# Kernel tuning notes

Measured on AMD Instinct MI355X. Metric: run time of the kernel, lower is better.

## Reference

```python
import math
import jax, jax.numpy as jnp
from jax import lax
import numpy as np

D_MODEL = 1024
BATCH = 8
SEQ = 4096
DEPTH = 2

GRID_W = 64
CTX_LEN = 256
EPS = 1e-6

GLA_HEADS = 4
GLA_DK = D_MODEL // 16
GLA_DV = D_MODEL // 8
GLA_QK = GLA_HEADS * GLA_DK
GLA_V = GLA_HEADS * GLA_DV
GLA_RANK = 16
GLA_TAU = 16.0
GLA_CHUNK = 16

GDN_HEADS = 4
GDN_DK = D_MODEL // 8
GDN_DV = D_MODEL // 8
GDN_QK = GDN_HEADS * GDN_DK
GDN_V = GDN_HEADS * GDN_DV
GDN_CONV_DIM = 2 * GDN_QK + GDN_V
CONV_W = 3
GDN_CHUNK = 64

D_MIX = GLA_V + GDN_V
D_FF = 4 * D_MODEL
PROJ_WIDTHS = (GLA_QK, GLA_QK, GLA_V, GLA_V, GLA_RANK, GDN_CONV_DIM, GDN_V, 2 * GDN_HEADS, 2 * GDN_HEADS)
PROJ_DIM = GLA_QK * 2 + GLA_V * 2 + GLA_RANK + GDN_CONV_DIM + GDN_V + 4 * GDN_HEADS


def rmsnorm(x, g):
    xf = x.astype(jnp.float32)
    y = xf * lax.rsqrt(jnp.mean(xf * xf, axis=-1, keepdims=True) + EPS)
    return (y * g.astype(jnp.float32)).astype(x.dtype)


def l2norm(x):
    return x * lax.rsqrt(jnp.sum(x * x, axis=-1, keepdims=True) + EPS)


def _heads(u, n_heads):
    B, T, _ = u.shape
    return u.reshape(B, T, n_heads, -1).transpose(0, 2, 1, 3)


def short_conv(u, w, rows):
    B, T, C = u.shape
    if rows is not None:
        u = u.reshape(B, rows, GRID_W, C)
    pad = CONV_W // 2
    up = jnp.pad(u, [(0, 0)] * (u.ndim - 2) + [(pad, pad), (0, 0)])
    L = u.shape[-2]
    y = sum(w[i] * up[..., i:i + L, :] for i in range(CONV_W))
    return y.reshape(B, T, C)


def gla_chunked(q, k, v, log_a, S0):
    B, H, T, DK = q.shape
    DV = v.shape[-1]
    C = GLA_CHUNK
    N = T // C
    q = q.reshape(B, H, N, C, DK)
    k = k.reshape(B, H, N, C, DK)
    v = v.reshape(B, H, N, C, DV)
    b = jnp.cumsum(log_a.reshape(B, H, N, C, DK), axis=3)
    b_last = b[:, :, :, -1:, :]
    causal = jnp.tril(jnp.ones((C, C), dtype=bool))[:, :, None]
    diff = b[:, :, :, :, None, :] - b[:, :, :, None, :, :]
    decay = jnp.exp(jnp.where(causal, diff, -jnp.inf))
    scores = jnp.sum(q[:, :, :, :, None, :] * k[:, :, :, None, :, :] * decay, axis=-1)
    intra = jnp.einsum('bhnij,bhnje->bhnie', scores, v)
    dS = jnp.einsum('bhnjd,bhnje->bhnde', k * jnp.exp(b_last - b), v)
    a_chunk = jnp.exp(b_last[:, :, :, 0, :])

    def step(S, inp):
        a_n, dS_n = inp
        return a_n[..., None] * S + dS_n, S

    S_fin, S_prev = lax.scan(step, S0, (jnp.moveaxis(a_chunk, 2, 0), jnp.moveaxis(dS, 2, 0)))
    S_prev = jnp.moveaxis(S_prev, 0, 2)
    inter = jnp.einsum('bhnid,bhnde->bhnie', q * jnp.exp(b), S_prev)
    return (intra + inter).reshape(B, H, T, DV), S_fin


def gdn_chunked(q, k, v, log_alpha, beta, S0):
    B, H, T, DK = q.shape
    DV = v.shape[-1]
    C = GDN_CHUNK
    N = T // C
    q = q.reshape(B, H, N, C, DK)
    k = k.reshape(B, H, N, C, DK)
    v = v.reshape(B, H, N, C, DV)
    beta = beta.reshape(B, H, N, C)
    g = jnp.cumsum(log_alpha.reshape(B, H, N, C), axis=-1)
    g_last = g[..., -1:]
    strict = jnp.tril(jnp.ones((C, C), dtype=bool), -1)
    incl = jnp.tril(jnp.ones((C, C), dtype=bool))
    gdiff = g[..., :, None] - g[..., None, :]
    kk = jnp.einsum('bhnid,bhnjd->bhnij', k, k)
    L = jnp.where(strict, beta[..., :, None] * kk * jnp.exp(jnp.where(strict, gdiff, 0.0)), 0.0)
    A = jnp.eye(C, dtype=L.dtype) + L
    U = lax.linalg.triangular_solve(A, beta[..., None] * v, left_side=True, lower=True, unit_diagonal=True)
    W = lax.linalg.triangular_solve(A, (beta * jnp.exp(g))[..., None] * k, left_side=True, lower=True,
                                    unit_diagonal=True)
    qk = jnp.einsum('bhnid,bhnjd->bhnij', q, k)
    Aqk = jnp.where(incl, qk * jnp.exp(jnp.where(incl, gdiff, 0.0)), 0.0)
    q_dec = q * jnp.exp(g)[..., None]
    k_dec = k * jnp.exp(g_last - g)[..., None]
    a_chunk = jnp.exp(g_last[..., 0])

    def step(S, inp):
        U_n, W_n, Aqk_n, qd_n, kd_n, a_n = inp
        delta = U_n - jnp.einsum('bhcd,bhde->bhce', W_n, S)
        o = jnp.einsum('bhcd,bhde->bhce', qd_n, S) + jnp.einsum('bhij,bhje->bhie', Aqk_n, delta)
        S_new = a_n[..., None, None] * S + jnp.einsum('bhcd,bhce->bhde', kd_n, delta)
        return S_new, o

    xs = tuple(jnp.moveaxis(t, 2, 0) for t in (U, W, Aqk, q_dec, k_dec, a_chunk))
    S_fin, o = lax.scan(step, S0, xs)
    return jnp.moveaxis(o, 0, 2).reshape(B, H, T, DV), S_fin


def prepare_mixers(h, w_in, w_lr, b_lr, conv_w, a_log, dt_bias, rows):
    f32 = jnp.float32
    B, T, _ = h.shape
    p = h @ w_in
    splits = np.cumsum(PROJ_WIDTHS)[:-1].tolist()
    q_a, k_a, v_a, g_a, r_a, qkv_b, g_b, a_b, beta_b = jnp.split(p, splits, axis=-1)
    gla_q = _heads(q_a.astype(f32), GLA_HEADS) * GLA_DK ** -0.5
    gla_k = _heads(k_a.astype(f32), GLA_HEADS)
    gla_v = _heads(v_a.astype(f32), GLA_HEADS)
    lr = jnp.einsum('btr,zrk->zbtk', r_a, w_lr) + b_lr[:, None, None, :]
    gla_log_a = (jax.nn.log_sigmoid(lr.astype(f32)) / GLA_TAU)
    gla_log_a = gla_log_a.reshape(2, B, T, GLA_HEADS, GLA_DK).transpose(0, 1, 3, 2, 4)
    qkv = jax.nn.silu(short_conv(qkv_b, conv_w, rows)).astype(f32)
    q_b, k_b, v_b = jnp.split(qkv, [GDN_QK, 2 * GDN_QK], axis=-1)
    gdn_q = l2norm(_heads(q_b, GDN_HEADS)) * GDN_DK ** -0.5
    gdn_k = l2norm(_heads(k_b, GDN_HEADS))
    gdn_v = _heads(v_b, GDN_HEADS)
    a = a_b.astype(f32).reshape(B, T, 2, GDN_HEADS)
    log_alpha = -jnp.exp(a_log.astype(f32)) * jax.nn.softplus(a + dt_bias.astype(f32))
    gdn_log_alpha = log_alpha.transpose(2, 0, 3, 1)
    gdn_beta = jax.nn.sigmoid(beta_b.astype(f32).reshape(B, T, 2, GDN_HEADS)).transpose(2, 0, 3, 1)
    return dict(gla_q=gla_q, gla_k=gla_k, gla_v=gla_v, gla_log_a=gla_log_a, gla_g=g_a.astype(f32),
                gdn_q=gdn_q, gdn_k=gdn_k, gdn_v=gdn_v, gdn_log_alpha=gdn_log_alpha, gdn_beta=gdn_beta,
                gdn_g=g_b.astype(f32))


def run_mixers(p, init):
    B = p['gla_q'].shape[0]
    if init is None:
        zg = jnp.zeros((B, GLA_HEADS, GLA_DK, GLA_DV), jnp.float32)
        zd = jnp.zeros((B, GDN_HEADS, GDN_DK, GDN_DV), jnp.float32)
        init = (zg, zg, zd, zd)
    o_gla, o_gdn, fin_gla, fin_gdn = 0.0, 0.0, [], []
    for d in range(2):
        f = (lambda u: jnp.flip(u, axis=2)) if d == 1 else (lambda u: u)
        oa, sa = gla_chunked(f(p['gla_q']), f(p['gla_k']), f(p['gla_v']), f(p['gla_log_a'][d]), init[d])
        ob, sb = gdn_chunked(f(p['gdn_q']), f(p['gdn_k']), f(p['gdn_v']), f(p['gdn_log_alpha'][d]),
                             f(p['gdn_beta'][d]), init[2 + d])
        o_gla = o_gla + f(oa)
        o_gdn = o_gdn + f(ob)
        fin_gla.append(sa)
        fin_gdn.append(sb)
    return o_gla, o_gdn, (fin_gla[0], fin_gla[1], fin_gdn[0], fin_gdn[1])


def merge_heads(o_gla, o_gdn, p, gla_norm_g, gdn_norm_g, w_out, dtype):
    B, _, T, _ = o_gla.shape
    ya = rmsnorm(o_gla, gla_norm_g).transpose(0, 2, 1, 3).reshape(B, T, GLA_V) * jax.nn.silu(p['gla_g'])
    yb = rmsnorm(o_gdn, gdn_norm_g).transpose(0, 2, 1, 3).reshape(B, T, GDN_V) * jax.nn.silu(p['gdn_g'])
    return jnp.concatenate([ya, yb], axis=-1).astype(dtype) @ w_out


def sq_relu_mlp(h, w1, w2):
    return jnp.square(jax.nn.relu(h @ w1)) @ w2


def setup_inputs(seed: int = 0) -> dict:
    key = jax.random.key(seed)
    ks = jax.random.split(key, 20)
    f32 = jnp.float32

    def nrm(k, shape, scale):
        return jax.random.normal(k, shape, f32) * scale

    x = nrm(ks[0], (BATCH, SEQ, D_MODEL), 1.0)
    c = nrm(ks[1], (BATCH, D_MODEL), 1.0)
    ctx = nrm(ks[2], (BATCH, CTX_LEN, D_MODEL), 1.0)
    c_ctx = nrm(ks[3], (D_MODEL,), 1.0)
    w_ada = nrm(ks[4], (DEPTH, D_MODEL, 6 * D_MODEL), 0.5 * D_MODEL ** -0.5)
    b_ada = nrm(ks[5], (DEPTH, 6 * D_MODEL), 0.01)
    norm1_g = 1.0 + nrm(ks[6], (DEPTH, D_MODEL), 0.02)
    norm2_g = 1.0 + nrm(ks[7], (DEPTH, D_MODEL), 0.02)
    w_in = nrm(ks[8], (DEPTH, D_MODEL, PROJ_DIM), D_MODEL ** -0.5)
    gla_w_lr = nrm(ks[9], (DEPTH, 2, GLA_RANK, GLA_QK), GLA_RANK ** -0.5)
    gla_b_lr = nrm(ks[10], (DEPTH, 2, GLA_QK), 0.1)
    gdn_conv_w = nrm(ks[11], (DEPTH, CONV_W, GDN_CONV_DIM), CONV_W ** -0.5)
    gdn_a_log = jnp.log(jax.random.uniform(ks[12], (DEPTH, 2, GDN_HEADS), f32, 1.0, 16.0))
    dt = jnp.exp(jax.random.uniform(ks[13], (DEPTH, 2, GDN_HEADS), f32, math.log(1e-3), math.log(1e-1)))
    gdn_dt_bias = dt + jnp.log(-jnp.expm1(-dt))
    gla_norm_g = 1.0 + nrm(ks[14], (DEPTH, GLA_DV), 0.02)
    gdn_norm_g = 1.0 + nrm(ks[15], (DEPTH, GDN_DV), 0.02)
    w_out = nrm(ks[16], (DEPTH, D_MIX, D_MODEL), D_MIX ** -0.5)
    w_ff1 = nrm(ks[17], (DEPTH, D_MODEL, D_FF), D_MODEL ** -0.5)
    w_ff2 = nrm(ks[18], (DEPTH, D_FF, D_MODEL), D_FF ** -0.5)
    final_norm_g = 1.0 + nrm(ks[19], (D_MODEL,), 0.02)
    return {"x": x, "c": c, "ctx": ctx, "c_ctx": c_ctx, "w_ada": w_ada, "b_ada": b_ada,
            "norm1_g": norm1_g, "norm2_g": norm2_g, "w_in": w_in, "gla_w_lr": gla_w_lr,
            "gla_b_lr": gla_b_lr, "gdn_conv_w": gdn_conv_w, "gdn_a_log": gdn_a_log,
            "gdn_dt_bias": gdn_dt_bias, "gla_norm_g": gla_norm_g, "gdn_norm_g": gdn_norm_g,
            "w_out": w_out, "w_ff1": w_ff1, "w_ff2": w_ff2, "final_norm_g": final_norm_g}


def reference(x, c, ctx, c_ctx, w_ada, b_ada, norm1_g, norm2_g, w_in, gla_w_lr, gla_b_lr, gdn_conv_w,
              gdn_a_log, gdn_dt_bias, gla_norm_g, gdn_norm_g, w_out, w_ff1, w_ff2, final_norm_g):
    B, T, _ = x.shape
    rows = T // GRID_W
    xc = ctx
    silu_c = jax.nn.silu(c)
    silu_cc = jax.nn.silu(c_ctx)
    for l in range(DEPTH):
        last = l == DEPTH - 1
        mod_x = (silu_c @ w_ada[l] + b_ada[l])[:, None, :]
        mod_c = silu_cc @ w_ada[l] + b_ada[l]
        sh1x, sc1x, gt1x, sh2x, sc2x, gt2x = jnp.split(mod_x, 6, axis=-1)
        sh1c, sc1c, gt1c, sh2c, sc2c, gt2c = jnp.split(mod_c, 6, axis=-1)
        hx = rmsnorm(x, norm1_g[l]) * (1.0 + sc1x) + sh1x
        hc = rmsnorm(xc, norm1_g[l]) * (1.0 + sc1c) + sh1c
        args = (w_in[l], gla_w_lr[l], gla_b_lr[l], gdn_conv_w[l], gdn_a_log[l], gdn_dt_bias[l])
        p_c = prepare_mixers(hc, *args, None)
# ... rest of the reference not shown
```

## Files before the change

### kernel.hip

```cpp
#ifndef EMU
#include <hip/hip_runtime.h>
#include <hip/hip_cooperative_groups.h>
#include <cstdio>
#include <cstdint>
namespace cg = cooperative_groups;
typedef short bf16x8 __attribute__((ext_vector_type(8)));
typedef short s16x4 __attribute__((ext_vector_type(4)));
typedef float f32x4 __attribute__((ext_vector_type(4)));
typedef float f32x2 __attribute__((ext_vector_type(2)));
typedef unsigned u32x4 __attribute__((ext_vector_type(4)));
typedef unsigned u32x2 __attribute__((ext_vector_type(2)));
#define LAS __attribute__((address_space(3)))
#define DEV __device__ __forceinline__
#define MDEV __device__ __forceinline__
#else
#define LAS
#define DEV static inline __attribute__((always_inline))
#define MDEV inline __attribute__((always_inline))
#endif
typedef unsigned short bf16_t;

#ifndef CFG_BATCH
#define CFG_BATCH 8
#define CFG_SEQ 4096
// ... 382 lines not shown
                    for (int n = 0; n < 2; ++n) acc[a][b][m][n] = (f32x4){0.f, 0.f, 0.f, 0.f};
        cur = nxt; cA = nA; cB = nB; ++ui;
        if (wr == 1) PG8_BAR;
    }
    PG8_WAIT_V(0);
    PG8_BAR;
#undef PG8_SA
#undef PG8_SB
#undef PG8_STAGE
#undef PG8_LDA
#undef PG8_LDB
#undef PG8_MMA
}

struct EpiIn {
    static constexpr bool PERM = true;
    const float* sumsq; const float* shw; unsigned char* ws;
    MDEV void operator()(const f32x4 (&acc)[2][2][4][2], const Unit& u, int wr, int wc, int fr, int fq) const {
        const int pn = u.pn;
        bf16_t* base; int ld, cofs;
        if (pn < 2) { base = (bf16_t*)(ws + T_PGLAQK); ld = 512; cofs = pn * 256; }
        else if (pn < 4) { base = (bf16_t*)(ws + T_PGLAV); ld = 512; cofs = (pn - 2) * 256; }
        else if (pn < 6) { base = (bf16_t*)(ws + T_PG); ld = 1024; cofs = (pn - 4) * 256; }
        else if (pn < 12) { base = (bf16_t*)(ws + T_PGDN); ld = 1536; cofs = (pn - 6) * 256; }
        else if (pn < 14) { base = (bf16_t*)(ws + T_PG); ld = 1024; cofs = 512 + (pn - 12) * 256; }
        else { base = nullptr; ld = 0; cofs = 0; }
        const int lc = wc * 32 + 8 * fq;
        const int r0 = u.pm * BM + wr * 64 + fr;
        const int b9t = mod_of_row(u.pm * BM); const bool uni = b9t == mod_of_row(u.pm * BM + BM - 1);
        float ssv[2][4];
#pragma unroll
        for (int ai = 0; ai < 2; ++ai)
#pragma unroll
            for (int m = 0; m < 4; ++m) ssv[ai][m] = sumsq[r0 + ai * HALF + m * 16];
        f32x4 bv[2][2];
        { const float* sh = shw + (size_t)b9t * NP + pn * BM + lc;
#pragma unroll
          for (int bj = 0; bj < 2; ++bj) { bv[bj][0] = *(const f32x4*)(sh + bj * HALF); bv[bj][1] = *(const f32x4*)(sh + bj * HALF + 4); } }
#pragma unroll
        for (int ai = 0; ai < 2; ++ai)
#pragma unroll
            for (int m = 0; m < 4; ++m) {
                const int row = r0 + ai * HALF + m * 16;
                const float rstd = frsq(ssv[ai][m] * (1.0f / D) + EPSN);
                if (!uni) { const float* sh = shw + (size_t)mod_of_row(row) * NP + pn * BM + lc;
#pragma unroll
                    for (int bj = 0; bj < 2; ++bj) { bv[bj][0] = *(const f32x4*)(sh + bj * HALF); bv[bj][1] = *(const f32x4*)(sh + bj * HALF + 4); } }
                if (base) {
#pragma unroll
                    for (int bj = 0; bj < 2; ++bj) {
                        const f32x4 v0 = acc[ai][bj][m][0] * rstd + bv[bj][0], v1 = acc[ai][bj][m][1] * rstd + bv[bj][1];
                        u32x4 w; w.x = cvt_pk_bf16(v0[0], v0[1]); w.y = cvt_pk_bf16(v0[2], v0[3]); w.z = cvt_pk_bf16(v1[0], v1[1]); w.w = cvt_pk_bf16(v1[2], v1[3]);
                        *(u32x4*)(base + (size_t)row * ld + cofs + lc + bj * HALF) = w;
                    }
                } else if (wc == 0) {
                    float* gp = (float*)(ws + WS_GATE) + (size_t)row * 32 + lc;
                    *(f32x4*)gp = acc[ai][0][m][0] * rstd + bv[0][0]; *(f32x4*)(gp + 4) = acc[ai][0][m][1] * rstd + bv[0][1];
                }
            }
    }
};
struct EpiFF1 {
    static constexpr bool PERM = true;
    const float* sumsq; const float* shw; bf16_t* hid;
    MDEV void operator()(const f32x4 (&acc)[2][2][4][2], const Unit& u, int wr, int wc, int fr, int fq) const {
        const int c0 = u.pn * BM + wc * 32 + 8 * fq;
        const int r0 = u.pm * BM + wr * 64 + fr;
        const int b9t = mod_of_row(u.pm * BM); const bool uni = b9t == mod_of_row(u.pm * BM + BM - 1);
        float ssv[2][4];
#pragma unroll
        for (int ai = 0; ai < 2; ++ai)
#pragma unroll
            for (int m = 0; m < 4; ++m) ssv[ai][m] = sumsq[r0 + ai * HALF + m * 16];
        f32x4 bv[2][2];
        { const float* sh = shw + (size_t)b9t * FF + c0;
#pragma unroll
          for (int bj = 0; bj < 2; ++bj) { bv[bj][0] = *(const f32x4*)(sh + bj * HALF); bv[bj][1] = *(const f32x4*)(sh + bj * HALF + 4); } }
#pragma unroll
        for (int ai = 0; ai < 2; ++ai)
#pragma unroll
            for (int m = 0; m < 4; ++m) {
                const int row = r0 + ai * HALF + m * 16;
                const float rstd = frsq(ssv[ai][m] * (1.0f / D) + EPSN);
                if (!uni) { const float* sh = shw + (size_t)mod_of_row(row) * FF + c0;
#pragma unroll
                    for (int bj = 0; bj < 2; ++bj) { bv[bj][0] = *(const f32x4*)(sh + bj * HALF); bv[bj][1] = *(const f32x4*)(sh + bj * HALF + 4); } }
#pragma unroll
                for (int bj = 0; bj < 2; ++bj) {
                    f32x4 v0 = acc[ai][bj][m][0] * rstd + bv[bj][0], v1 = acc[ai][bj][m][1] * rstd + bv[bj][1];
#pragma unroll
                    for (int e = 0; e < 4; ++e) { const float a = fmaxf(v0[e], 0.f), b = fmaxf(v1[e], 0.f); v0[e] = a * a; v1[e] = b * b; }
                    u32x4 w; w.x = cvt_pk_bf16(v0[0], v0[1]); w.y = cvt_pk_bf16(v0[2], v0[3]); w.z = cvt_pk_bf16(v1[0], v1[1]); w.w = cvt_pk_bf16(v1[2], v1[3]);
                    *(u32x4*)(hid + (size_t)row * FF + c0 + bj * HALF) = w;
                }
            }
    }
};
struct EpiRes {
    static constexpr bool PERM = false;
    const float* res_lat; const float* res_ctx;
    float* out_lat; float* out_ctx;
    const float* gt;
    const float* gsn;
    bf16_t* anext; float* ssn;
    MDEV void operator()(const f32x4 (&acc)[2][2][4][2], const Unit& u, int wr, int wc, int fr, int fq) const {
        const int c0 = u.pn * BM + wc * 32 + 4 * fq;
        float part[2][4];
        const int b9t = mod_of_row(u.pm * BM); const bool uni = b9t == mod_of_row(u.pm * BM + BM - 1);
        f32x4 gtv[2][2], gsv[2][2];
#pragma unroll
        for (int bj = 0; bj < 2; ++bj)
#pragma unroll
            for (int n = 0; n < 2; ++n) { const int col = c0 + bj * HALF + n * 16;
                gtv[bj][n] = *(const f32x4*)(gt + (size_t)b9t * 6 * D + col); gsv[bj][n] = gsn ? *(const f32x4*)(gsn + (size_t)b9t * D + col) : (f32x4){0.f, 0.f, 0.f, 0.f}; }
#pragma unroll
        for (int aim = 0; aim < 4; ++aim) {
            const int ai = aim >> 1;
            f32x4 rv[2][2][2];
#pragma unroll
            for (int m2 = 0; m2 < 2; ++m2) { const int m = 2 * (aim & 1) + m2; const int row = u.pm * BM + ai * HALF + wr * 64 + m * 16 + fr;
                const float* rp = row < RL ? res_lat + (size_t)row * D : res_ctx + (size_t)(row - RL) * D;
#pragma unroll
                for (int bj = 0; bj < 2; ++bj)
#pragma unroll
                    for (int n = 0; n < 2; ++n) rv[m2][bj][n] = *(const f32x4*)(rp + c0 + bj * HALF + n * 16); }
#pragma unroll
            for (int m2 = 0; m2 < 2; ++m2) {
                const int m = 2 * (aim & 1) + m2;
                const int row = u.pm * BM + ai * HALF + wr * 64 + m * 16 + fr;
                float* op = row < RL ? out_lat + (size_t)row * D : out_ctx + (size_t)(row - RL) * D;
                if (!uni) { const int b9 = mod_of_row(row);
#pragma unroll
                    for (int bj = 0; bj < 2; ++bj)
#pragma unroll
                        for (int n = 0; n < 2; ++n) { const int col = c0 + bj * HALF + n * 16;
                            gtv[bj][n] = *(const f32x4*)(gt + (size_t)b9 * 6 * D + col); if (gsn) gsv[bj][n] = *(const f32x4*)(gsn + (size_t)b9 * D + col); } }
                float s = 0.f;
#pragma unroll
                for (int bj = 0; bj < 2; ++bj)
#pragma unroll
                    for (int n = 0; n < 2; ++n) {
                        const int col = c0 + bj * HALF + n * 16;
                        const f32x4 xn = rv[m2][bj][n] + gtv[bj][n] * acc[ai][bj][m][n];
                        *(f32x4*)(op + col) = xn;
                        s += (xn[0] * xn[0] + xn[1] * xn[1]) + (xn[2] * xn[2] + xn[3] * xn[3]);
                        if (gsn) { const f32x4 gs = gsv[bj][n]; u32x2 w; w.x = cvt_pk_bf16(xn[0] * gs[0], xn[1] * gs[1]); w.y = cvt_pk_bf16(xn[2] * gs[2], xn[3] * gs[3]);
                            *(u32x2*)(anext + (size_t)row * D + col) = w; }
                    }
                part[ai][m] = s;
            }
        }
        if (ssn) {
#pragma unroll
            for (int ai = 0; ai < 2; ++ai) {
                float v[4];
#pragma unroll
                for (int m = 0; m < 4; ++m) { float s = part[ai][m]; s += wshfl_xor(s, 16); s += wshfl_xor(s, 32); v[m] = s; }
                const float mine = fq == 0 ? v[0] : fq == 1 ? v[1] : fq == 2 ? v[2] : v[3];
                atomic_addf(ssn + u.pm * BM + ai * HALF + wr * 64 + fq * 16 + fr, mine);
            }
        }
    }
};
}

DEV int swz256(int row, int chunk16) { return row * 256 + (((chunk16) ^ (row & 15)) << 4); }
DEV bf16_t* gdn_qkvn_row(unsigned char* ws, int row) {
    return row < RL ? (bf16_t*)(ws + T_PGDN) + (size_t)row * 1536 : (bf16_t*)(ws + WS_QKVNC) + (size_t)(row - RL) * 1536;
}
#ifndef EMU
DEV unsigned row_ror1(unsigned v) { return (unsigned)__builtin_amdgcn_update_dpp(0, (int)v, 0x121, 0xf, 0xf, false); }
DEV unsigned row_ror15(unsigned v) { return (unsigned)__builtin_amdgcn_update_dpp(0, (int)v, 0x12f, 0xf, 0xf, false); }
#else
DEV unsigned row_ror1(unsigned v) { const int l = threadIdx.x & 63; return __builtin_bit_cast(unsigned, emu_shfl(__builtin_bit_cast(float, v), (l & ~15) | ((l - 1) & 15))); }
DEV unsigned row_ror15(unsigned v) { const int l = threadIdx.x & 63; return __builtin_bit_cast(unsigned, emu_shfl(__builtin_bit_cast(float, v), (l & ~15) | ((l + 1) & 15))); }
#endif
DEV u32x4 ror1x4(const u32x4 v) { const unsigned a = v.x, b = v.y, c = v.z, d = v.w; u32x4 r; r.x = row_ror1(a); r.y = row_ror1(b); r.z = row_ror1(c); r.w = row_ror1(d); return r; }
DEV u32x4 ror15x4(const u32x4 v) { const unsigned a = v.x, b = v.y, c = v.z, d = v.w; u32x4 r; r.x = row_ror15(a); r.y = row_ror15(b); r.z = row_ror15(c); r.w = row_ror15(d); return r; }
DEV u32x4 shfl4(const u32x4 v, int src) {
    const unsigned a = v.x, b = v.y, c = v.z, d = v.w;
    u32x4 r;
    r.x = __builtin_bit_cast(unsigned, wshfl(__builtin_bit_cast(float, a), src));
    r.y = __builtin_bit_cast(unsigned, wshfl(__builtin_bit_cast(float, b), src));
    r.z = __builtin_bit_cast(unsigned, wshfl(__builtin_bit_cast(float, c), src));
    r.w = __builtin_bit_cast(unsigned, wshfl(__builtin_bit_cast(float, d), src));
    return r;
}
DEV void gdn_conv_unit(const Params& P, const LAS float* cwl, int l, int gc, int h, int part, int lane) {
    const int fr = lane & 15, fq = lane >> 4;
    const int row0 = gc * 64; const bool is_ctx = row0 >= RL;
    const bf16_t* raw = (const bf16_t*)(P.ws + T_PGDN) + part * 512 + h * 128 + 8 * fq;
    u32x4 c0[4][4], hp[4], hn[4];
#pragma unroll
    for (int it = 0; it < 4; ++it)
#pragma unroll
        for (int s4 = 0; s4 < 4; ++s4) c0[it][s4] = *(const u32x4*)(raw + (size_t)(row0 + 16 * it + fr) * 1536 + 32 * s4);
    { bool hasp = false, hasn = false;
      if (is_ctx) { const int pos0 = (row0 - RL) % CTX; hasp = pos0 > 0; hasn = pos0 + 64 < CTX; }
      const unsigned mp = hasp ? 0xffffffffu : 0u, mn = hasn ? 0xffffffffu : 0u;
      const bf16_t* rp = raw + (size_t)(hasp ? row0 - 1 : row0) * 1536; const bf16_t* rn = raw + (size_t)(hasn ? row0 + 64 : row0) * 1536;
#pragma unroll
      for (int s4 = 0; s4 < 4; ++s4) { hp[s4] = *(const u32x4*)(rp + 32 * s4) & mp; hn[s4] = *(const u32x4*)(rn + 32 * s4) & mn; } }
    const LAS float* cwp = cwl + part * 512 + h * 128 + 8 * fq;
#pragma unroll
    for (int it = 0; it < 4; ++it) {
        float y[4][8]; float ssq = 0.f;
#pragma unroll
        for (int s4 = 0; s4 < 4; ++s4) {
            const u32x4 up = ror1x4(c0[it][s4]), dn = ror15x4(c0[it][s4]);
            u32x4 upb, dnb;
            if (it > 0) upb = ror1x4(c0[it > 0 ? it - 1 : 0][s4]); else upb = hp[s4];
            if (it < 3) dnb = ror15x4(c0[it < 3 ? it + 1 : 3][s4]); else dnb = hn[s4];
            const u32x4 cm = fr > 0 ? up : upb, cp = fr < 15 ? dn : dnb, cc = c0[it][s4];
            const LAS float* cw = cwp + 32 * s4;
            f32x4 w0[2], w1[2], w2[2];
#pragma unroll
            for (int e = 0; e < 2; ++e) { w0[e] = *(const LAS f32x4*)(cw + 4 * e); w1[e] = *(const LAS f32x4*)(cw + 1536 + 4 * e); w2[e] = *(const LAS f32x4*)(cw + 3072 + 4 * e); }
#pragma unroll
            for (int j = 0; j < 4; ++j) {
                const int e = j >> 1, o = (j & 1) * 2;
                const float a = w0[e][o] * bflo(cm[j]) + w1[e][o] * bflo(cc[j]) + w2[e][o] * bflo(cp[j]);
                const float b = w0[e][o + 1] * bfhi(cm[j]) + w1[e][o + 1] * bfhi(cc[j]) + w2[e][o + 1] * bfhi(cp[j]);
                const float sa = silu_f(a), sb = silu_f(b);
                y[s4][2 * j] = sa; y[s4][2 * j + 1] = sb; ssq += sa * sa + sb * sb;
            }
        }
        float scale = 1.f;
        if (part < 2) { ssq += wshfl_xor(ssq, 16); ssq += wshfl_xor(ssq, 32); scale = 1.0f / sqrtf(ssq + EPSN); if (part == 0) scale *= 0.08838834764831845f; }
        bf16_t* orow = gdn_qkvn_row(P.ws, row0 + 16 * it + fr) + part * 512 + h * 128 + 8 * fq;
#pragma unroll
        for (int s4 = 0; s4 < 4; ++s4) { u32x4 w;
#pragma unroll
            for (int j = 0; j < 4; ++j) w[j] = pk2(y[s4][2 * j] * scale, y[s4][2 * j + 1] * scale);
            *(u32x4*)(orow + 32 * s4) = w; }
        SCHED_FENCE();
    }
}
DEV void gdn_mat_unit(const Params& P, LAS unsigned char* slot, LAS float* gb, int l, int gc, int h, int dir, int lane) {
    const int fr = lane & 15, fq = lane >> 4;
    const int row0 = gc * 64;
    unsigned char* item = P.ws + T_TAQK + (size_t)((gc * 4 + h) * 2 + dir) * TAQK_ITEM;
    bf16x8 Qf[4][4], Kf[4][4];
    { const bf16_t* qn0 = gdn_qkvn_row(P.ws, row0 + fr) + h * 128 + 8 * fq;
#pragma unroll
      for (int it = 0; it < 4; ++it)
#pragma unroll
        for (int s4 = 0; s4 < 4; ++s4) { Qf[it][s4] = *(const bf16x8*)(qn0 + (size_t)it * 16 * 1536 + 32 * s4); Kf[it][s4] = *(const bf16x8*)(qn0 + 512 + (size_t)it * 16 * 1536 + 32 * s4); } }
    { const int tok = dir ? 63 - lane : lane;
      const float* gr = (const float*)(P.ws + WS_GATE) + (size_t)(row0 + tok) * 32;
      const float av = gr[16 + dir * 4 + h], bbv = gr[24 + dir * 4 + h];
      const float la = -fexp(P.gdn_a_log[(l * 2 + dir) * 4 + h]) * softplus_f(av + P.gdn_dt_bias[(l * 2 + dir) * 4 + h]);
      const float beta = sigmoid_f(bbv);
      float g = la;
#pragma unroll
      for (int o = 1; o < 64; o <<= 1) { const float t = wshfl_up(g, o); if (lane >= o) g += t; }
      const float gl = wshfl(g, 63);
      gb[tok] = g; gb[64 + tok] = beta;
      float* sc = (float*)(item + 16384);
      sc[tok] = fexp(g); sc[64 + tok] = fexp(gl - g); sc[128 + tok] = beta; sc[192 + tok] = fexp(gl); }
    wave_sync();
    float gi[4][4], bi[4][4], gjv[4];
#pragma unroll
    for (int it = 0; it < 4; ++it) { const f32x4 gv = *(const LAS f32x4*)(gb + 16 * it + 4 * fq), bv = *(const LAS f32x4*)(gb + 64 + 16 * it + 4 * fq);
#pragma unroll
        for (int r = 0; r < 4; ++r) { gi[it][r] = gv[r]; bi[it][r] = bv[r]; } }
#pragma unroll
    for (int jt = 0; jt < 4; ++jt) gjv[jt] = gb[16 * jt + fr];
#pragma unroll
    for (int it = 0; it < 4; ++it)
#pragma unroll
        for (int jt = 0; jt < 4; ++jt) {
            f32x4 c = {0.f, 0.f, 0.f, 0.f};
            if (dir ? jt >= it : jt <= it) {
#pragma unroll
            for (int s4 = 0; s4 < 4; ++s4) c = mfma16(Qf[it][s4], Kf[jt][s4], c);
            }
            const int j = 16 * jt + fr; const float gj = gjv[jt];
#pragma unroll
            for (int r = 0; r < 4; ++r) { const int i = 16 * it + 4 * fq + r; const bool keep = dir ? j >= i : j <= i;
                const float v = c[r] * fexp(fminf(gi[it][r] - gj, 0.f)) * (keep ? 1.f : 0.f);
                *(LAS bf16_t*)(slot + (i * 64 + j) * 2) = (bf16_t)f2bf(v); }
        }
    wave_sync();
#pragma unroll 1
    for (int q = 0; q < 8; ++q) { const int off = (lane + 64 * q) * 16; *(u32x4*)(item + 8192 + off) = *(const LAS u32x4*)(slot + off); }
    wave_sync();
    LAS float* W = (LAS float*)slot;
#pragma unroll
    for (int it = 0; it < 4; ++it)
#pragma unroll
        for (int jt = 0; jt < 4; ++jt) {
            f32x4 c = {0.f, 0.f, 0.f, 0.f};
            if (dir ? jt >= it : jt <= it) {
#pragma unroll
            for (int s4 = 0; s4 < 4; ++s4) c = mfma16(Kf[it][s4], Kf[jt][s4], c);
            }
            const int j = 16 * jt + fr, jp = dir ? 63 - j : j; const float gj = gjv[jt];
#pragma unroll
            for (int r = 0; r < 4; ++r) { const int i = 16 * it + 4 * fq + r, ip = dir ? 63 - i : i;
                W[jp * 64 + ip] = bi[it][r] * c[r] * fexp(fminf(gi[it][r] - gj, 0.f)) * (jp < ip ? 1.f : 0.f); }
        }
    wave_sync();
    const int nj = dir ? 63 - lane : lane;
#pragma unroll 1
    for (int bk = 0; bk < 8; ++bk) {
        float sacc[8];
#pragma unroll
        for (int e = 0; e < 8; ++e) sacc[e] = (8 * bk + e == lane) ? 1.f : 0.f;
#pragma unroll 8
        for (int m = 0; m < 8 * bk; ++m) {
            const float xm = lane <= m ? W[m * 64 + lane] : 0.f;
            const f32x4 l0 = *(const LAS f32x4*)(W + m * 64 + 8 * bk), l1 = *(const LAS f32x4*)(W + m * 64 + 8 * bk + 4);
#pragma unroll
            for (int e = 0; e < 4; ++e) { sacc[e] -= l0[e] * xm; sacc[4 + e] -= l1[e] * xm; }
        }
        float xb[8];
#pragma unroll
        for (int e = 0; e < 8; ++e) {
            float v = sacc[e];
#pragma unroll
            for (int m = 0; m < e; ++m) v -= W[(8 * bk + m) * 64 + 8 * bk + e] * xb[m];
            xb[e] = v;
        }
#pragma unroll
        for (int e = 0; e < 8; ++e) if (lane <= 8 * bk + e) W[(8 * bk + e) * 64 + lane] = xb[e];
    }
    float x[64];
#pragma unroll
    for (int i = 0; i < 64; ++i) x[i] = lane <= i ? W[i * 64 + lane] : 0.f;
    wave_sync();
#pragma unroll
    for (int i = 0; i < 64; ++i) { const int ni = dir ? 63 - i : i; *(LAS bf16_t*)(slot + (ni * 64 + nj) * 2) = (bf16_t)f2bf(x[i]); }
    wave_sync();
#pragma unroll 1
    for (int q = 0; q < 8; ++q) { const int off = (lane + 64 * q) * 16; *(u32x4*)(item + off) = *(const LAS u32x4*)(slot + off); }
    wave_sync();
}
constexpr int PREP_CW = 0, PREP_SLOT0 = 18432, PREP_SLOT_STRIDE = 17408;
constexpr size_t CTL_QUEUE_OFS = 20480;
DEV int queue_pull(const Params& P, int inst, int vb, int first, int total, int lane) {
    unsigned* head = (unsigned*)(P.ws + WS_CTL + CTL_QUEUE_OFS + (size_t)(inst * 8 + (vb & 7)) * 256);
    unsigned k = 0;
#ifndef EMU
    if (lane == 0) k = __hip_atomic_fetch_add(head, 1u, __ATOMIC_RELAXED, __HIP_MEMORY_SCOPE_AGENT);
    k = (unsigned)__builtin_amdgcn_readfirstlane((int)k);
#else
    if (lane == 0) k = __atomic_fetch_add(head, 1u, __ATOMIC_SEQ_CST);
    k = __builtin_bit_cast(unsigned, wshfl(__builtin_bit_cast(float, k), 0));
#endif
    const long u = (long)first + (vb & 7) + 8l * k;
    return u < total ? (int)u : -1;
}
DEV void phase_prep_a(const Params& P, LAS unsigned char* lds, int l, int vb, int nvb) {
    const int tid = tidx(), wave = uniform_i(tid >> 6), lane = tid & 63;
    LAS float* cwl = (LAS float*)(lds + PREP_CW);
    { float tmp[9];
#pragma unroll
      for (int u = 0; u < 9; ++u) tmp[u] = P.gdn_conv_w[(size_t)l * 3 * 1536 + tid + u * NT];
#pragma unroll
      for (int u = 0; u < 9; ++u) cwl[tid + u * NT] = tmp[u]; }
    block_sync();
#pragma unroll 1
    for (int it = vb * NWAVE + wave; it >= 0 && it < NCH * 12; it = queue_pull(P, 2 * l, vb, nvb * NWAVE, NCH * 12, lane)) { const int part = it % 3, gh = it / 3; gdn_conv_unit(P, cwl, l, gh >> 2, gh & 3, part, opaque_i(lane)); }
    block_sync();
    if (l == 1) convert_weights(P, lds, vb, nvb, 1);
}
DEV void phase_prep_b(const Params& P, LAS unsigned char* lds, int l, int vb, int nvb) {
    const int tid = tidx(), wave = uniform_i(tid >> 6), lane = tid & 63;
    LAS unsigned char* slot = lds + wave * PREP_SLOT_STRIDE;
#pragma unroll 1
    for (int it = vb * NWAVE + wave; it >= 0 && it < NCH * 8; it = queue_pull(P, 2 * l + 1, vb, nvb * NWAVE, NCH * 8, lane)) gdn_mat_unit(P, slot, (LAS float*)(slot + 16384), l, it >> 3, (it >> 1) & 3, it & 1, opaque_i(lane));
    block_sync();
}

DEV int swz128(int row, int chunk16) { return row * 128 + (((chunk16) ^ ((row >> 1) & 7)) << 4); }
DEV bf16x8 pack_bf8(const f32x4& a, const f32x4& b) {
    u32x4 w; w.x = pk2(a[0], a[1]); w.y = pk2(a[2], a[3]); w.z = pk2(b[0], b[1]); w.w = pk2(b[2], b[3]); return __builtin_bit_cast(bf16x8, w);
}
DEV bf16x8 join_s4(const s16x4& a, const s16x4& b) { return (bf16x8){a[0], a[1], a[2], a[3], b[0], b[1], b[2], b[3]}; }
DEV bf16x8 afrag_pi256(const LAS unsigned char* tile, int row, int s, int fq) {
    const u32x2 lo = *(const LAS u32x2*)(tile + swz256(row, 4 * s + (fq >> 1)) + (fq & 1) * 8);
    const u32x2 hi = *(const LAS u32x2*)(tile + swz256(row, 4 * s + 2 + (fq >> 1)) + (fq & 1) * 8);
    return __builtin_bit_cast(bf16x8, (u32x4){lo.x, lo.y, hi.x, hi.y});
}
DEV bf16x8 afrag_pi128(const LAS unsigned char* tile, int row, int s, int fq) {
    const u32x2 lo = *(const LAS u32x2*)(tile + swz128(row, 4 * s + (fq >> 1)) + (fq & 1) * 8);
    const u32x2 hi = *(const LAS u32x2*)(tile + swz128(row, 4 * s + 2 + (fq >> 1)) + (fq & 1) * 8);
    return __builtin_bit_cast(bf16x8, (u32x4){lo.x, lo.y, hi.x, hi.y});
}
constexpr int GDN_ITEMS = NB * 16, GLA_ITEMS = NB * 8;
constexpr int GB_K = 0, GB_Q = 16384, GB_T = 32768, GB_AQ = 40960, GB_V = 49152, GB_SC = 57344, GB_SIZE = 58368;

DEV void gdn_chunk_of_step(int b, int dir, int s, int& gc) {
    if (s < NCC) { const int c = dir ? NCC - 1 - s : s; gc = RL / 64 + b * NCC + c; }
    else { const int c2 = s - NCC; const int c = dir ? NCL - 1 - c2 : c2; gc = b * NCL + c; }
}
DEV void gdn_issue_loads(const Params& P, LAS unsigned char* buf, int lw, int lane, int gc, int h, int dir, int dvh);
DEV void gdn_issue_loads(const Params& P, LAS unsigned char* buf, int lw, int lane, int gc, int h, int dir, int dvh) {
    const int row0 = gc * 64;
    const unsigned char* item = P.ws + T_TAQK + (size_t)((gc * 4 + h) * 2 + dir) * TAQK_ITEM;
#pragma unroll
    for (int jj = 0; jj < 4; ++jj) { const int j = 4 * jj + lw, r = 4 * j + (lane >> 4), ch = (lane & 15) ^ (r & 15);
        const bf16_t* rp = gdn_qkvn_row(P.ws, row0 + r) + h * 128 + ch * 8;
        pg8::glds16(rp, buf + GB_Q + 1024 * j); pg8::glds16(rp + 512, buf + GB_K + 1024 * j); }
#pragma unroll
    for (int jj = 0; jj < 2; ++jj) { const int j = 4 * jj + lw, r = 8 * j + (lane >> 3), pos = lane & 7, ch = pos ^ ((r >> 1) & 7);
        pg8::glds16(item + (r * 64 + ch * 8) * 2, buf + GB_T + 1024 * j); pg8::glds16(item + 8192 + (r * 64 + ch * 8) * 2, buf + GB_AQ + 1024 * j);
        pg8::glds16(gdn_qkvn_row(P.ws, row0 + r) + 1024 + h * 128 + dvh * 64 + pos * 8, buf + GB_V + 1024 * j); }
    if (lw == 0) pg8::glds16(item + 16384 + lane * 16, buf + GB_SC);
}
DEV void gdn_scan_item(const Params& P, LAS unsigned char* lds, int item, bool ctx_out) {
    const int tid = tidx(), wave = uniform_i(tid >> 6), lane0 = tid & 63;
    const int b = item % NB, rest = item / NB, h = rest >> 2, dir = (rest >> 1) & 1, dvh = rest & 1;
    constexpr int NS = NCC + NCL;
    const bool loader = wave >= 4; const int lw = wave - 4;
    int gc;
    if (loader) { gdn_chunk_of_step(b, dir, 0, gc); gdn_issue_loads(P, lds, lw, lane0, gc, h, dir, dvh); }
    f32x4 S[8];
#pragma unroll
    for (int i = 0; i < 8; ++i) S[i] = (f32x4){0.f, 0.f, 0.f, 0.f};
    if (loader) VM_DRAIN();
    RAW_BAR();
    for (int s = 0; s < NS; ++s) {
        LAS unsigned char* buf = lds + (s & 1) * GB_SIZE;
        if (loader) {
            if (s + 1 < NS) { gdn_chunk_of_step(b, dir, s + 1, gc); gdn_issue_loads(P, lds + ((s + 1) & 1) * GB_SIZE, lw, opaque_i(lane0), gc, h, dir, dvh); }
        } else {
            gdn_chunk_of_step(b, dir, s, gc);
            const int row0 = gc * 64, n0 = 16 * wave;
            const int lane = opaque_i(lane0), fr = lane & 15, fq = lane >> 4;
            const LAS float* SC = (const LAS float*)(buf + GB_SC);
            bf16x8 Sb[4];
#pragma unroll
            for (int k = 0; k < 4; ++k) Sb[k] = pack_bf8(S[2 * k], S[2 * k + 1]);
            f32x4 rr[4];
            { bf16x8 Af[4][4];
#pragma unroll
              for (int mt = 0; mt < 4; ++mt)
#pragma unroll
                for (int k = 0; k < 4; ++k) Af[mt][k] = afrag_pi256(buf + GB_K, 16 * mt + fr, k, fq);
              f32x4 acc[4];
#pragma unroll
              for (int mt = 0; mt < 4; ++mt) acc[mt] = (f32x4){0.f, 0.f, 0.f, 0.f};
#pragma unroll
              for (int k = 0; k < 4; ++k)
#pragma unroll
                for (int mt = 0; mt < 4; ++mt) acc[mt] = mfma16(Af[mt][k], Sb[k], acc[mt]);
#pragma unroll
              for (int mt = 0; mt < 4; ++mt) {
                const f32x4 eg = *(const LAS f32x4*)(SC + 16 * mt + 4 * fq), be = *(const LAS f32x4*)(SC + 128 + 16 * mt + 4 * fq);
#pragma unroll
                for (int j = 0; j < 4; ++j) { const float v = bf2f(*(const LAS bf16_t*)(buf + GB_V + (16 * mt + 4 * fq + j) * 128 + (n0 + fr) * 2)); rr[mt][j] = be[j] * (v - eg[j] * acc[mt][j]); }
              } }
            SCHED_FENCE();
            bf16x8 Rb[2] = {pack_bf8(rr[0], rr[1]), pack_bf8(rr[2], rr[3])};
            f32x4 dl[4];
            { bf16x8 Tf[4][2];
#pragma unroll
              for (int it = 0; it < 4; ++it)
#pragma unroll
                for (int k = 0; k < 2; ++k) Tf[it][k] = afrag_pi128(buf + GB_T, 16 * it + fr, k, fq);
#pragma unroll
              for (int it = 0; it < 4; ++it) dl[it] = (f32x4){0.f, 0.f, 0.f, 0.f};
#pragma unroll
              for (int k = 0; k < 2; ++k)
#pragma unroll
                for (int it = 0; it < 4; ++it) dl[it] = mfma16(Tf[it][k], Rb[k], dl[it]); }
            SCHED_FENCE();
            bf16x8 Db[2] = {pack_bf8(dl[0], dl[1]), pack_bf8(dl[2], dl[3])};
            { f32x4 ds[4];
#pragma unroll
              for (int mt = 0; mt < 4; ++mt) { const f32x4 el = *(const LAS f32x4*)(SC + 64 + 16 * mt + 4 * fq); ds[mt] = dl[mt] * el; }
              bf16x8 Dp[2] = {pack_bf8(ds[0], ds[1]), pack_bf8(ds[2], ds[3])};
              const float ach = SC[192];
#pragma unroll
              for (int dkt = 0; dkt < 8; ++dkt) S[dkt] = S[dkt] * ach;
#pragma unroll
              for (int hf = 0; hf < 2; ++hf) {
                  bf16x8 Kt[4][2];
#pragma unroll
                  for (int d4 = 0; d4 < 4; ++d4)
#pragma unroll
                    for (int k = 0; k < 2; ++k) {
                        const int dkt = 4 * hf + d4;
                        const int row = 32 * k + 4 * fq + ((lane >> 2) & 3), ch = 2 * dkt + ((lane & 3) >> 1), off = (lane & 1) * 8;
                        Kt[d4][k] = join_s4(lds_tr16(buf + GB_K + swz256(row, ch) + off), lds_tr16(buf + GB_K + swz256(row + 16, ch) + off));
                    }
#pragma unroll
                  for (int k = 0; k < 2; ++k)
#pragma unroll
                    for (int d4 = 0; d4 < 4; ++d4) S[4 * hf + d4] = mfma16(Kt[d4][k], Dp[k], S[4 * hf + d4]);
                  SCHED_FENCE();
              } }
            SCHED_FENCE();
            const bool want_o = ctx_out || row0 < RL;
            if (want_o) {
                LAS unsigned char* ost = lds + 2 * GB_SIZE + wave * 2048;
                f32x4 oa[4];
                { bf16x8 Qf[4][4];
#pragma unroll
                  for (int it = 0; it < 4; ++it)
#pragma unroll
                    for (int k = 0; k < 4; ++k) Qf[it][k] = afrag_pi256(buf + GB_Q, 16 * it + fr, k, fq);
#pragma unroll
                  for (int it = 0; it < 4; ++it) oa[it] = (f32x4){0.f, 0.f, 0.f, 0.f};
#pragma unroll
                  for (int k = 0; k < 4; ++k)
#pragma unroll
                    for (int it = 0; it < 4; ++it) oa[it] = mfma16(Qf[it][k], Sb[k], oa[it]); }
                SCHED_FENCE();
                { bf16x8 Gf[4][2];
#pragma unroll
                  for (int it = 0; it < 4; ++it)
#pragma unroll
                    for (int k = 0; k < 2; ++k) Gf[it][k] = afrag_pi128(buf + GB_AQ, 16 * it + fr, k, fq);
#pragma unroll
                  for (int it = 0; it < 4; ++it) oa[it] = oa[it] * *(const LAS f32x4*)(SC + 16 * it + 4 * fq);
#pragma unroll
                  for (int k = 0; k < 2; ++k)
#pragma unroll
                    for (int it = 0; it < 4; ++it) oa[it] = mfma16(Gf[it][k], Db[k], oa[it]); }
#pragma unroll
                for (int it = 0; it < 4; ++it)
#pragma unroll
                    for (int j = 0; j < 4; ++j) *(LAS bf16_t*)(ost + (16 * it + 4 * fq + j) * 32 + fr * 2) = (bf16_t)f2bf(oa[it][j]);
                wave_sync();
                bf16_t* og = (bf16_t*)(P.ws + T_OGDN) + ((size_t)dir * ROWS + row0) * 512 + h * 128 + dvh * 64 + n0;
#pragma unroll
                for (int i = 0; i < 2; ++i) { const int c = lane + 64 * i, row = c >> 1, half = c & 1;
                    *(u32x4*)(og + (size_t)row * 512 + half * 8) = *(const LAS u32x4*)(ost + row * 32 + half * 16); }
            }
        }
        if (loader) VM_DRAIN(); else LGKM_DRAIN();
        RAW_BAR();
    }
    VM_DRAIN(); block_sync();
}

constexpr int GL_RAW = 0, GL_RA = 32768, GL_V = 40960, GL_QK = 73728, GL_P = 106496, GL_VEC = 114688, GL_OST = 116736;
struct GlaDmaOff { unsigned qk[2], v[4], ra; };
DEV void gla_dma_offsets(GlaDmaOff& o, int pw, int lane) {
#pragma unroll
    for (int jj = 0; jj < 2; ++jj) { const int j = 4 * jj + pw, r = 8 * j + (lane >> 3), ch = (lane & 7) ^ ((r >> 1) & 7); o.qk[jj] = (unsigned)(r * 512 + ch * 8) * 2u; }
#pragma unroll
    for (int jj = 0; jj < 4; ++jj) { const int j = 4 * jj + pw, r = 4 * j + (lane >> 4), ch = (lane & 15) ^ (r & 15); o.v[jj] = (unsigned)(r * 512 + ch * 8) * 2u; }
    { const int idx = pw * 64 + lane, r = idx >> 2, c4 = idx & 3; o.ra = (unsigned)(r * 32 + c4 * 4) * 4u; }
}
DEV void gla_issue_raw(const Params& P, LAS unsigned char* lds, int slot, int pw, const GlaDmaOff& o, int gc, int h) {
    const size_t row0 = (size_t)gc * 64;
    const unsigned char* qk = P.ws + T_PGLAQK + (row0 * 512 + h * 64) * 2;
    LAS unsigned char* dst = lds + GL_RAW + slot * 16384;
#pragma unroll
    for (int jj = 0; jj < 2; ++jj) { const int j = 4 * jj + pw; pg8::glds16(qk + o.qk[jj], dst + 1024 * j); pg8::glds16(qk + 512 + o.qk[jj], dst + 8192 + 1024 * j); }
    pg8::glds16(P.ws + WS_GATE + row0 * 128 + o.ra, lds + GL_RA + slot * 4096 + 1024 * pw);
}
DEV void gla_issue_v(const Params& P, LAS unsigned char* lds, int slot, int pw, const GlaDmaOff& o, int gc, int h) {
    const unsigned char* vp = P.ws + T_PGLAV + ((size_t)gc * 64 * 512 + h * 128) * 2;
#pragma unroll
    for (int jj = 0; jj < 4; ++jj) { const int j = 4 * jj + pw; pg8::glds16(vp + o.v[jj], lds + GL_V + slot * 16384 + 1024 * j); }
}
template <bool BARB, int DIRC>
DEV void gla_alpha(LAS unsigned char* lds, int rslot, int oslot, int pw, int lane, const float (&wb)[4], float blr, const int (&offr)[4]) {
    constexpr int dir = DIRC, mtstep = DIRC ? -2048 : 2048;
    const int c = lane & 15, g = lane >> 4, dk = 16 * pw + c;
    const LAS float* RA = (const LAS float*)(lds + GL_RA + rslot * 4096);
    float bcs[4][4]; float toff = 0.f, bmid = 0.f;
    const int ra0 = (dir ? 63 - c : c) * 16 + g, rastep = dir ? -256 : 256;
#pragma unroll
    for (int mt = 0; mt < 4; ++mt) {
        f32x4 acc = {0.f, 0.f, 0.f, 0.f};
#pragma unroll
        for (int kk = 0; kk < 4; ++kk) acc = mfma4f32(RA[ra0 + mt * rastep + 4 * kk], wb[kk], acc);
        float run = 0.f;
#pragma unroll
        for (int r = 0; r < 4; ++r) { const float x = acc[r] + blr; run += (fminf(x, 0.f) - flog_raw(1.f + fexp_raw(-fabsf(x)))) * (1.0f / 16.0f); bcs[mt][r] = run; }
        const float t0 = wshfl(run, c), t1 = wshfl(run, c + 16), t2 = wshfl(run, c + 32), t3 = wshfl(run, c + 48);
        const float goff = (g > 0 ? t0 : 0.f) + (g > 1 ? t1 : 0.f) + (g > 2 ? t2 : 0.f);
#pragma unroll
        for (int r = 0; r < 4; ++r) bcs[mt][r] += toff + goff;
        toff += (t0 + t1) + (t2 + t3);
        if (mt == 1) bmid = toff;
    }
    const float blast = toff;
    if (BARB) { LGKM_DRAIN(); PROF_B(10); RAW_BAR(); PROF_E(10); }
    const LAS unsigned char* rq = lds + GL_RAW + rslot * 16384; LAS unsigned char* oq = lds + GL_QK + oslot * 16384;
    bf16_t qr[4][4], kr[4][4];
#pragma unroll
    for (int mt = 0; mt < 4; ++mt)
#pragma unroll
        for (int r = 0; r < 4; ++r) { const int off = offr[r] + mt * mtstep; qr[mt][r] = *(const LAS bf16_t*)(rq + off); kr[mt][r] = *(const LAS bf16_t*)(rq + 8192 + off); }
#pragma unroll
    for (int mt = 0; mt < 4; ++mt)
#pragma unroll
        for (int r = 0; r < 4; ++r) { const float bb = bcs[mt][r];
            const int off = offr[r] + mt * mtstep;
            const float ef = fexp_raw(bb - bmid), eb = frcp(ef);
            const float qv = bf2f(qr[mt][r]) * 0.125f * ef, kv = bf2f(kr[mt][r]) * eb;
            const unsigned pr = pk2(qv, kv);
            *(LAS bf16_t*)(oq + off) = (bf16_t)(pr & 0xffffu); *(LAS bf16_t*)(oq + 8192 + off) = (bf16_t)(pr >> 16); }
    if (g == 0) { LAS float* VEC = (LAS float*)(lds + GL_VEC + oslot * 1024); VEC[dk] = fexp_raw(bmid); VEC[64 + dk] = fexp_raw(blast - bmid); VEC[128 + dk] = fexp_raw(blast); }
}
DEV void gla_scan_item(const Params& P, LAS unsigned char* lds, int l, int item, bool ctx_out) {
    const int tid = tidx(), wave = uniform_i(tid >> 6), lane0 = tid & 63;
    const int b = item % NB, rest = item / NB, h = rest >> 1, dir = rest & 1;
    constexpr int NS = NCC + NCL;
    const bool producer = wave >= 4; const int pw = wave - 4, cw = wave;
    int gc;
    if (producer) {
        float wl[4];
        { const int dk = 16 * pw + (lane0 & 15);
#pragma unroll
          for (int kk = 0; kk < 4; ++kk) wl[kk] = P.gla_w_lr[(((size_t)l * 2 + dir) * 16 + 4 * kk + (lane0 >> 4)) * 256 + h * 64 + dk]; }
        const float blr = P.gla_b_lr[((size_t)l * 2 + dir) * 256 + h * 64 + 16 * pw + (lane0 & 15)];
        int offr[4];
        { const int dk = 16 * pw + (lane0 & 15), g = lane0 >> 4;
#pragma unroll
          for (int r = 0; r < 4; ++r) { const int ip = 4 * g + r, tok = dir ? 63 - ip : ip; offr[r] = swz128(tok, dk >> 3) + (dk & 7) * 2; } }
        GlaDmaOff dmo; gla_dma_offsets(dmo, pw, lane0);
        gdn_chunk_of_step(b, dir, 0, gc); gla_issue_raw(P, lds, 0, pw, dmo, gc, h); gla_issue_v(P, lds, 0, pw, dmo, gc, h);
        if (NS > 1) { gdn_chunk_of_step(b, dir, 1, gc); gla_issue_raw(P, lds, 1, pw, dmo, gc, h); }
        VM_DRAIN(); RAW_BAR();
        if (dir) gla_alpha<false, 1>(lds, 0, 0, pw, lane0, wl, blr, offr); else gla_alpha<false, 0>(lds, 0, 0, pw, lane0, wl, blr, offr);
        LGKM_DRAIN(); RAW_BAR();
#pragma unroll 1
        for (int s = 0; s < NS; ++s) {
            const int lane = opaque_i(lane0);
            if (s + 2 < NS) { gdn_chunk_of_step(b, dir, s + 2, gc); gla_issue_raw(P, lds, s & 1, pw, dmo, gc, h); }
            if (s + 1 < NS) { gdn_chunk_of_step(b, dir, s + 1, gc); gla_issue_v(P, lds, (s + 1) & 1, pw, dmo, gc, h);
// ... 334 lines not shown
```

Before: 2.932 ms.

## Use MFMA blocked triangular inverse with 16-row blocks in GDN WY prep

Replaces the scalar 8-row blocked forward substitution for the 64x64 unit-lower-triangular inverse with 16-row blocks. The off-diagonal updates now go through 4x4x4 f32 MFMA accumulations, and each diagonal 16x16 block is solved with vectorized LDS row reads. The goal is fewer scalar FMA/LDS operations in the per-chunk WY preparation. In exchange it adds more wave syncs and LDS writes of intermediate products, and it changes the order of floating-point accumulation.

```diff
diff --git a/kernel.hip b/kernel.hip
--- a/kernel.hip
+++ b/kernel.hip
@@ -708,28 +708,42 @@
         }
     wave_sync();
     const int nj = dir ? 63 - lane : lane;
-#pragma unroll 1
-    for (int bk = 0; bk < 8; ++bk) {
-        float sacc[8];
-#pragma unroll
-        for (int e = 0; e < 8; ++e) sacc[e] = (8 * bk + e == lane) ? 1.f : 0.f;
-#pragma unroll 8
-        for (int m = 0; m < 8 * bk; ++m) {
-            const float xm = lane <= m ? W[m * 64 + lane] : 0.f;
-            const f32x4 l0 = *(const LAS f32x4*)(W + m * 64 + 8 * bk), l1 = *(const LAS f32x4*)(W + m * 64 + 8 * bk + 4);
-#pragma unroll
-            for (int e = 0; e < 4; ++e) { sacc[e] -= l0[e] * xm; sacc[4 + e] -= l1[e] * xm; }
-        }
-        float xb[8];
-#pragma unroll
-        for (int e = 0; e < 8; ++e) {
-            float v = sacc[e];
-#pragma unroll
-            for (int m = 0; m < e; ++m) v -= W[(8 * bk + m) * 64 + 8 * bk + e] * xb[m];
-            xb[e] = v;
-        }
-#pragma unroll
-        for (int e = 0; e < 8; ++e) if (lane <= 8 * bk + e) W[(8 * bk + e) * 64 + lane] = xb[e];
+#pragma unroll
+    for (int bk = 0; bk < 4; ++bk) {
+        if (bk > 0) {
+#pragma unroll
+            for (int nt = 0; nt < bk; ++nt) {
+                f32x4 acc = {0.f, 0.f, 0.f, 0.f};
+#pragma unroll
+                for (int m0 = 16 * nt; m0 < 16 * bk; m0 += 4) {
+                    const int m = m0 + fq;
+                    const float av = W[m * 64 + 16 * bk + fr];
+                    const float xv = W[m * 64 + 16 * nt + fr];
+                    const float bvv = (16 * nt + fr <= m) ? xv : 0.f;
+                    acc = mfma4f32(av, bvv, acc);
+                }
+                wave_sync();
+#pragma unroll
+                for (int r = 0; r < 4; ++r) W[(16 * bk + 4 * fq + r) * 64 + 16 * nt + fr] = acc[r];
+            }
+            wave_sync();
+        }
+        float v[16];
+#pragma unroll
+        for (int r = 0; r < 16; ++r) { const float a = (bk > 0 && lane < 16 * bk) ? W[(16 * bk + r) * 64 + lane] : 0.f; v[r] = ((16 * bk + r == lane) ? 1.f : 0.f) - a; }
+#pragma unroll
+        for (int rp = 0; rp < 15; ++rp) {
+            const float xp = v[rp];
+            const LAS float* lrow = W + (16 * bk + rp) * 64 + 16 * bk;
+#pragma unroll
+            for (int q4 = (rp + 1) / 4; q4 < 4; ++q4) { const f32x4 lv = *(const LAS f32x4*)(lrow + 4 * q4);
+#pragma unroll
+                for (int e = 0; e < 4; ++e) if (4 * q4 + e > rp) v[4 * q4 + e] -= lv[e] * xp; }
+        }
+        wave_sync();
+#pragma unroll
+        for (int r = 0; r < 16; ++r) if (lane <= 16 * bk + r) W[(16 * bk + r) * 64 + lane] = v[r];
+        wave_sync();
     }
     float x[64];
 #pragma unroll
```

Result: no change. 2.891 ms (-1.4%).
